# Performance work log

Measured on AMD Instinct MI355X. Metric: run time of the kernel, lower is better.

## Reference

```python
"""One layer of a hybrid decoder trunk: parallel DSA-style sparse attention and RWKV-7 time-mixing branches with a Griffin-style gated merge, then a SwiGLU FFN, a Gemma-3n-style per-layer embedding, and a final RMSNorm.

Inputs:
  x         (BATCH, SEQ, D_MODEL) float32  residual stream
  p         (DEPTH, BATCH, SEQ, D_PLE) float32  per-layer input embeddings
  positions (BATCH, SEQ) int32  rotary positions
  plus all learned parameters, each stacked with a leading DEPTH axis.
Output: (BATCH, SEQ, D_MODEL).
"""
import jax, jax.numpy as jnp
from jax import lax

D_MODEL = 4096
BATCH = 2
SEQ = 8192
DEPTH = 1

N_HEADS_A = 16
HEAD_DIM_A = 128
N_KV_A = 4
D_A = N_HEADS_A * HEAD_DIM_A
KV_DIM = N_KV_A * HEAD_DIM_A
N_HEADS_IDX = 16
HEAD_DIM_IDX = 128
D_IDX_Q = N_HEADS_IDX * HEAD_DIM_IDX
TOPK_MAX = 256
Q_BLOCK = 128
ROPE_THETA = 10000.0
HEAD_DIM_B = 64
D_B = 2048
N_HEADS_B = D_B // HEAD_DIM_B
LORA_DECAY = 96
LORA_A = 96
LORA_GATE = 256
GN_EPS = 64e-5
IN_SIZES = (D_A, KV_DIM, KV_DIM, D_IDX_Q, HEAD_DIM_IDX, N_HEADS_IDX, D_B, D_B, D_B)
D_IN = D_A + 2 * KV_DIM + D_IDX_Q + HEAD_DIM_IDX + N_HEADS_IDX + 3 * D_B
D_FF = ((8 * D_MODEL // 3 + 255) // 256) * 256
D_PLE = 256
RMS_EPS = 1e-6


def _rms(x):
    x32 = x.astype(jnp.float32)
    return (x32 * lax.rsqrt(jnp.mean(x32 * x32, axis=-1, keepdims=True) + RMS_EPS)).astype(x.dtype)


def rmsnorm(x, g):
    return _rms(x) * g


def rope(t, positions):
    d = t.shape[-1]
    inv_freq = ROPE_THETA ** (-jnp.arange(0, d, 2, dtype=jnp.float32) / d)
    ang = positions.astype(jnp.float32)[..., None] * inv_freq
    cos = jnp.cos(ang)[:, :, None, :].astype(t.dtype)
    sin = jnp.sin(ang)[:, :, None, :].astype(t.dtype)
    t1, t2 = t[..., : d // 2], t[..., d // 2:]
    return jnp.concatenate([t1 * cos - t2 * sin, t1 * sin + t2 * cos], axis=-1)


def token_shift(t):
    return jnp.pad(t, ((0, 0), (1, 0), (0, 0)))[:, :-1]


def split_in(proj):
    outs, start = [], 0
    for size in IN_SIZES:
        outs.append(proj[..., start:start + size])
        start += size
    return outs


def dsa_attention(q, k, v, q_idx, k_idx, w_idx):
    """q: (B,S,H,hd); k,v: (B,S,G,hd); q_idx: (B,S,HI,dI); k_idx: (B,S,dI); w_idx: (B,S,HI).
    Indexer I[t,s] = sum_h w[t,h] relu(q_idx[t,h].k_idx[s]); each query keeps top-k causal keys,
    gathers them and runs softmax attention over the gathered set only. Returns (B,S,D_A)."""
    B, S = q.shape[0], q.shape[1]
    topk = min(TOPK_MAX, S // 4)
    nb = S // Q_BLOCK
    key_pos = jnp.arange(S)

    def to_blocks(t):
        return jnp.moveaxis(t.reshape((B, nb, Q_BLOCK) + t.shape[2:]), 1, 0)

    def one_block(args):
        blk, q_blk, qi_blk, wi_blk = args
        q_pos = blk * Q_BLOCK + jnp.arange(Q_BLOCK)
        causal = key_pos[None, :] <= q_pos[:, None]
        logits = jnp.einsum('bqhd,bsd->bqhs', qi_blk, k_idx) * (HEAD_DIM_IDX ** -0.5)
        score = jnp.einsum('bqh,bqhs->bqs', wi_blk, jax.nn.relu(logits)).astype(jnp.float32)
        score = jnp.where(causal[None], score, -jnp.inf)
        _, idx = lax.top_k(score, topk)
        k_sel = jax.vmap(lambda kk, ii: kk[ii])(k, idx)
        v_sel = jax.vmap(lambda vv, ii: vv[ii])(v, idx)
        qg = q_blk.reshape(B, Q_BLOCK, N_KV_A, N_HEADS_A // N_KV_A, HEAD_DIM_A)
        s = jnp.einsum('bqgnd,bqkgd->bqgnk', qg, k_sel).astype(jnp.float32) * (HEAD_DIM_A ** -0.5)
        valid = idx <= q_pos[None, :, None]
        s = jnp.where(valid[:, :, None, None, :], s, -jnp.inf)
        prob = jax.nn.softmax(s, axis=-1).astype(v.dtype)
        o = jnp.einsum('bqgnk,bqkgd->bqgnd', prob, v_sel)
        return o.reshape(B, Q_BLOCK, D_A)

    out = lax.map(one_block, (jnp.arange(nb), to_blocks(q), to_blocks(q_idx), to_blocks(w_idx)))
    return jnp.moveaxis(out, 0, 1).reshape(B, S, D_A)


def rwkv7_time_mix(xn, r, k, v, mu_rkv, mu_wag, w0, w1, w2, a0, a1, a2, g1, g2,
                   k_k, k_a, r_k, ln_w, ln_b):
    """RWKV-7 time mixing. xn: (B,S,D); r,k,v: (B,S,D_B) from the combined projection. Returns (B,S,D_B)."""
    B, S, _ = xn.shape
    dt = xn.dtype
    r = r + (token_shift(r) - r) * mu_rkv[0]
    k = k + (token_shift(k) - k) * mu_rkv[1]
    v = v + (token_shift(v) - v) * mu_rkv[2]
    xx = token_shift(xn) - xn
    xw = xn + xx * mu_wag[0]
    xa = xn + xx * mu_wag[1]
    xg = xn + xx * mu_wag[2]
    w = -jax.nn.softplus(-(w0 + jnp.tanh(xw @ w1) @ w2)) - 0.5
    decay = jnp.exp(-jnp.exp(w.astype(jnp.float32)))
    a = jax.nn.sigmoid(a0 + (xa @ a1) @ a2)
    g = jax.nn.sigmoid(xg @ g1) @ g2
    kk = (k * k_k).astype(jnp.float32).reshape(B, S, N_HEADS_B, HEAD_DIM_B)
    kk = kk / jnp.maximum(jnp.linalg.norm(kk, axis=-1, keepdims=True), 1e-12)
    k = k * (1.0 + (a - 1.0) * k_a)

    def heads(t):
        return jnp.moveaxis(t.astype(jnp.float32).reshape(B, S, N_HEADS_B, HEAD_DIM_B), 1, 0)

    a_h = a.astype(jnp.float32).reshape(B, S, N_HEADS_B, HEAD_DIM_B)
    xs = (heads(r), heads(decay), heads(k), heads(v),
          jnp.moveaxis(-kk, 1, 0), jnp.moveaxis(kk * a_h, 1, 0))

    def step(state, inp):
        r_t, w_t, k_t, v_t, a_t, b_t = inp
        sa = jnp.einsum('bhij,bhj->bhi', state, a_t)
        state = (state * w_t[:, :, None, :] + sa[..., None] * b_t[:, :, None, :]
                 + v_t[..., None] * k_t[:, :, None, :])
        return state, jnp.einsum('bhij,bhj->bhi', state, r_t)

    state0 = jnp.zeros((B, N_HEADS_B, HEAD_DIM_B, HEAD_DIM_B), jnp.float32)
    _, y = lax.scan(step, state0, xs)
    y = jnp.moveaxis(y, 0, 1)
    mu = jnp.mean(y, axis=-1, keepdims=True)
    var = jnp.mean(jnp.square(y - mu), axis=-1, keepdims=True)
    y = ((y - mu) * lax.rsqrt(var + GN_EPS)).reshape(B, S, D_B).astype(dt) * ln_w + ln_b
    rh = r.reshape(B, S, N_HEADS_B, HEAD_DIM_B)
    kh = k.reshape(B, S, N_HEADS_B, HEAD_DIM_B)
    vh = v.reshape(B, S, N_HEADS_B, HEAD_DIM_B)
    bonus = jnp.sum(rh * kh * r_k, axis=-1, keepdims=True) * vh
    return (y + bonus.reshape(B, S, D_B)) * g


def setup_inputs(seed: int = 0) -> dict:
    key = jax.random.key(seed)
    ks = jax.random.split(key, 40)
    L, D = DEPTH, D_MODEL

    def nrm(k, shape, scale):
        return jax.random.normal(k, shape, jnp.float32) * scale

    def uni(k, shape):
        return jax.random.uniform(k, shape, jnp.float32)

    return {
        "x": nrm(ks[0], (BATCH, SEQ, D), 1.0),
        "p": nrm(ks[1], (L, BATCH, SEQ, D_PLE), 1.0),
        "positions": jnp.broadcast_to(jnp.arange(SEQ, dtype=jnp.int32), (BATCH, SEQ)),
        "norm_mix": 1.0 + nrm(ks[2], (L, D), 0.02),
        "w_in": nrm(ks[3], (L, D, D_IN), D ** -0.5),
        "mu_rkv": uni(ks[4], (L, 3, D_B)),
        "mu_wag": uni(ks[5], (L, 3, D)),
        "w0": nrm(ks[6], (L, D_B), 0.5),
        "w1": nrm(ks[7], (L, D, LORA_DECAY), D ** -0.5),
        "w2": nrm(ks[8], (L, LORA_DECAY, D_B), 0.1 * LORA_DECAY ** -0.5),
        "a0": nrm(ks[9], (L, D_B), 0.1),
        "a1": nrm(ks[10], (L, D, LORA_A), D ** -0.5),
        "a2": nrm(ks[11], (L, LORA_A, D_B), 0.1 * LORA_A ** -0.5),
        "g1": nrm(ks[12], (L, D, LORA_GATE), D ** -0.5),
        "g2": nrm(ks[13], (L, LORA_GATE, D_B), LORA_GATE ** -0.5),
        "k_k": 0.85 + nrm(ks[14], (L, D_B), 0.02),
        "k_a": 1.0 + nrm(ks[15], (L, D_B), 0.02),
        "r_k": nrm(ks[16], (L, N_HEADS_B, HEAD_DIM_B), 0.05),
        "ln_w": 1.0 + nrm(ks[17], (L, D_B), 0.02),
        "ln_b": nrm(ks[18], (L, D_B), 0.02),
        "w_pa": nrm(ks[19], (L, D_A, D), D_A ** -0.5),
        "w_pb": nrm(ks[20], (L, D_B, D), D_B ** -0.5),
        "w_gate": nrm(ks[21], (L, D, 2 * D), D ** -0.5),
        "b_gate": nrm(ks[22], (L, 2 * D), 0.02),
        "w_o": nrm(ks[23], (L, D, D), D ** -0.5),
        "norm_ffn": 1.0 + nrm(ks[24], (L, D), 0.02),
        "w_ffn1": nrm(ks[25], (L, D, D_FF), D ** -0.5),
        "w_ffn3": nrm(ks[26], (L, D, D_FF), D ** -0.5),
        "w_ffn2": nrm(ks[27], (L, D_FF, D), D_FF ** -0.5),
        "w_ple_gate": nrm(ks[28], (L, D, D), D ** -0.5),
        "w_ple": nrm(ks[29], (L, D_PLE, D), D_PLE ** -0.5),
        "norm_final": 1.0 + nrm(ks[30], (D,), 0.02),
    }


def reference(x, p, positions, norm_mix, w_in, mu_rkv, mu_wag, w0, w1, w2, a0, a1, a2,
              g1, g2, k_k, k_a, r_k, ln_w, ln_b, w_pa, w_pb, w_gate, b_gate, w_o,
              norm_ffn, w_ffn1, w_ffn3, w_ffn2, w_ple_gate, w_ple, norm_final):
    B, S, _ = x.shape
    h = x
    for i in range(DEPTH):
        xn = rmsnorm(h, norm_mix[i])
        q, k, v, qi, ki, wi, rb, kb, vb = split_in(xn @ w_in[i])
        q = rope(q.reshape(B, S, N_HEADS_A, HEAD_DIM_A), positions)
        k = rope(k.reshape(B, S, N_KV_A, HEAD_DIM_A), positions)
        v = v.reshape(B, S, N_KV_A, HEAD_DIM_A)
        qi = rope(qi.reshape(B, S, N_HEADS_IDX, HEAD_DIM_IDX), positions)
        ki = rope(ki[:, :, None, :], positions)[:, :, 0, :]
        wi = wi * (N_HEADS_IDX ** -0.5)
        y_a = dsa_attention(q, k, v, qi, ki, wi) @ w_pa[i]
        y_b = rwkv7_time_mix(xn, rb, kb, vb, mu_rkv[i], mu_wag[i], w0[i], w1[i], w2[i],
                             a0[i], a1[i], a2[i], g1[i], g2[i], k_k[i], k_a[i], r_k[i],
                             ln_w[i], ln_b[i]) @ w_pb[i]
        gates = jax.nn.sigmoid(xn @ w_gate[i] + b_gate[i])
        g_a, g_b = gates[..., :D_MODEL], gates[..., D_MODEL:]
        h = h + (g_a * y_a + g_b * y_b) @ w_o[i]
        xf = rmsnorm(h, norm_ffn[i])
        h = h + (jax.nn.silu(xf @ w_ffn1[i]) * (xf @ w_ffn3[i])) @ w_ffn2[i]
        h = h + jax.nn.sigmoid(_rms(h) @ w_ple_gate[i]) * (p[i] @ w_ple[i])
    return rmsnorm(h, norm_final)
```

## Files before the change

kernel.hip:

```cpp
#include <hip/hip_runtime.h>
#include <cstdio>
#include <cstdint>
__device__ __forceinline__ int lane_opaque() { int l; asm volatile("v_mbcnt_lo_u32_b32 %0, -1, 0\n\tv_mbcnt_hi_u32_b32 %0, -1, %0" : "=v"(l)); return l; }

namespace pg8 {
#define PG8_LAS __attribute__((address_space(3)))
typedef unsigned short bf16_t;
typedef short bf16x8 __attribute__((ext_vector_type(8)));
typedef float f32x4 __attribute__((ext_vector_type(4)));
typedef unsigned u32x4 __attribute__((ext_vector_type(4)));
constexpr int BM = 256, BK = 64, HALF = 128, HTB = HALF * BK * 2  , STAGE_BYTES = 8 * HTB, NXCD = 8, WGM = 8;

__host__ __device__ __forceinline__ int lds_byte(int r, int c) { const int st = (r >> 4) * 2 + (c >> 5), rr = r & 15, cc = c & 31, ob = rr * 64 + cc * 2; return st * 1024 + (ob ^ (((ob >> 9) & 1) << 5)); }
__host__ __device__ __forceinline__ void stage_rc(int b, int& R, int& C) { const int st = b / 1024, sb = b % 1024, swz = sb ^ (((sb >> 9) & 1) << 5); R = (st >> 1) * 16 + swz / 64; C = (st & 1) * 32 + (swz % 64) / 2; }
__host__ __device__ __forceinline__ int perm32(int rho) { const int n = rho >> 4, i = rho & 15; return 8 * (i >> 2) + 4 * n + (i & 3); }

struct Unit { int pm, pn; };
struct Gemm { const bf16_t* A; const bf16_t* Bt; int M, N, K; };

struct StaticOrder {
    int nM, nN, nwg, G, c;
    __host__ __device__ void init(int M, int N, int G_, int c_) { nM = M / BM; nN = N / BM; nwg = nM * nN; G = G_; c = c_; }
    __host__ __device__ bool next(int i, Unit& u) const {
        const long L = (long)i * G + c; if (L >= nwg) return false;
// ... 615 lines not shown
            epi::unpack8(*(const v4u*)(L + (size_t)m * LORA_LD + ca + j0), c0, c1);
            if ((m & (SEQ - 1)) != 0) epi::unpack8(*(const v4u*)(L + (size_t)(m - 1) * LORA_LD + cbb + j0), p0, p1);
            o0 = c0 + p0; o1 = c1 + p1;
            if (which == 0) {
#pragma unroll
                for (int t = 0; t < 4; ++t) { o0[t] = 1.0f - 2.0f / (__expf(2.0f * o0[t]) + 1.0f); o1[t] = 1.0f - 2.0f / (__expf(2.0f * o1[t]) + 1.0f); } }
            if (which == 2) {
#pragma unroll
                for (int t = 0; t < 4; ++t) { o0[t] = sigmoidf_(o0[t]); o1[t] = sigmoidf_(o1[t]); } }
        }
        *(v4u*)(A + ((size_t)which * M + m) * 256 + j0) = epi::pack8(o0, o1);
    }
}

constexpr int IDX_TS = 272;
constexpr int IDX_TILE_BYTES = 64 * IDX_TS;
constexpr int IDX_HIST_OFF = 2 * IDX_TILE_BYTES;

DI unsigned fkey(float f) { unsigned u = __builtin_bit_cast(unsigned, f); if (u == 0x80000000u) u = 0u; return (u & 0x80000000u) ? ~u : (u | 0x80000000u); }

DI void indexer_unit(unsigned char* ws, LAS unsigned char* lds, int b, int blk, float* scratch, int wave) {
    const int lane = lane_opaque(), tid = wave * 64 + lane;
    const bf16* qi = (const bf16*)(ws + WS_QI); const bf16* ki = (const bf16*)(ws + WS_KI); const float* wi = (const float*)(ws + WS_WI);
    const int t0 = blk * 32, mrow0 = b * SEQ + t0;
    const int r = lane & 31, kh = lane >> 5, aq = (r >> 2) & 1, ah = (r & 3) + 4 * (r >> 3);
    bf16x8 af[2][8]; f32x4 wg[2][4];
#pragma unroll
    for (int rt = 0; rt < 2; ++rt) {
        const bf16* src = qi + (size_t)(mrow0 + 4 * wave + 2 * rt + aq) * DIQ + ah * HDI + 8 * kh;
#pragma unroll
        for (int ks = 0; ks < 8; ++ks) af[rt][ks] = *(const bf16x8*)(src + 16 * ks);
        const float* wsrc = wi + (size_t)(mrow0 + 4 * wave + 2 * rt + kh) * NHI;
#pragma unroll
        for (int j = 0; j < 4; ++j) wg[rt][j] = *(const f32x4*)(wsrc + 4 * j) * 0.08838834764831845f;
    }
    const int nk = (t0 + 32 + 63) >> 6;
    const int lkey = tid >> 3, lpart = tid & 7;
    const bf16* kbase = ki + (size_t)(b * SEQ) * HDI;
    v4u st0, st1;
    { const v4u* g = (const v4u*)(kbase + (size_t)lkey * HDI + lpart * 16); st0 = g[0]; st1 = g[1]; }
    __syncthreads();
    { LAS v4u* d = (LAS v4u*)(lds + lkey * IDX_TS + lpart * 32); d[0] = st0; d[1] = st1; }
    __syncthreads();
#pragma unroll
    for (int rt = 0; rt < 2; ++rt) {
#pragma unroll
        for (int ks = 0; ks < 8; ++ks) asm volatile("; pin %0" : "+v"(af[rt][ks]));
#pragma unroll
        for (int j = 0; j < 4; ++j) asm volatile("; pin %0" : "+v"(wg[rt][j])); }
    for (int kt = 0; kt < nk; ++kt) {
        if (kt + 1 < nk) { const v4u* g = (const v4u*)(kbase + (size_t)((kt + 1) * 64 + lkey) * HDI + lpart * 16); st0 = g[0]; st1 = g[1]; }
        const LAS unsigned char* tb = lds + (kt & 1) * IDX_TILE_BYTES;
#pragma unroll
        for (int ct = 0; ct < 2; ++ct) {
            bf16x8 bfr[8];
#pragma unroll
            for (int ks = 0; ks < 8; ++ks) bfr[ks] = *(const LAS bf16x8*)(tb + (32 * ct + r) * IDX_TS + (16 * ks + 8 * kh) * 2);
#pragma unroll
            for (int rt = 0; rt < 2; ++rt) {
                f32x16 c;
#pragma unroll
                for (int j = 0; j < 16; ++j) c[j] = 0.f;
#pragma unroll
                for (int ks = 0; ks < 8; ++ks) c = __builtin_amdgcn_mfma_f32_32x32x16_bf16(af[rt][ks], bfr[ks], c, 0, 0, 0);
                float s = 0.f;
#pragma unroll
                for (int j = 0; j < 16; ++j) s += wg[rt][j >> 2][j & 3] * __builtin_amdgcn_fmed3f(c[j], 0.f, 3.0e38f);
                scratch[(size_t)(4 * wave + 2 * rt + kh) * SEQ + kt * 64 + 32 * ct + r] = s;
            }
        }
        if (kt + 1 < nk) { LAS v4u* d = (LAS v4u*)(lds + ((kt + 1) & 1) * IDX_TILE_BYTES + lkey * IDX_TS + lpart * 32); d[0] = st0; d[1] = st1; }
        asm volatile("s_waitcnt lgkmcnt(0)" ::: "memory"); __builtin_amdgcn_s_barrier(); asm volatile("" ::: "memory");
    }
}

DI void select_unit(unsigned char* ws, LAS unsigned char* lds, int b, int blk, const float* scratch, int wave) {
    int* idx = (int*)(ws + WS_IDX);
    LAS unsigned* hist = (LAS unsigned*)(lds + IDX_HIST_OFF + wave * 8192);
    for (int qq = 0; qq < 4; ++qq) {
        const int lane = lane_opaque(); const unsigned long long lt_mask = (1ull << lane) - 1ull;
        const int ql = wave * 4 + qq, t = blk * 32 + ql, n = t + 1;
        const float* sc = scratch + (size_t)ql * SEQ; int* out = idx + (size_t)(b * SEQ + t) * TOPK;
        if (n <= TOPK) { for (int e = lane; e < TOPK; e += 64) out[e] = (e < n) ? e : 0; continue; }
        const int n4 = (n + 3) >> 2;
        v4u key[32];
#pragma unroll
        for (int j = 0; j < 32; ++j) { key[j] = (v4u){0u, 0u, 0u, 0u};
            if (64 * j < n4) { const int gi = 64 * j + lane; if (gi < n4) { const f32x4 v = *(const f32x4*)(sc + 4 * gi); const int e0 = 4 * gi;
                key[j].x = fkey(v[0]); key[j].y = (e0 + 1 < n) ? fkey(v[1]) : 0u; key[j].z = (e0 + 2 < n) ? fkey(v[2]) : 0u; key[j].w = (e0 + 3 < n) ? fkey(v[3]) : 0u; } } }
        unsigned prefix = 0u, pmask = 0u; int kk = TOPK;
        for (int pass = 0; pass < 4; ++pass) {
            const int shift = 24 - 8 * pass;
#pragma unroll
            for (int z = 0; z < 8; ++z) *(LAS v4u*)(hist + 4 * (lane + 64 * z)) = (v4u){0u, 0u, 0u, 0u};
            LAS unsigned* hc = hist + 256 * (lane & 7);
#pragma unroll
            for (int j = 0; j < 32; ++j) if (64 * j < n4) {
#pragma unroll
                for (int c = 0; c < 4; ++c) { const unsigned u = key[j][c]; if ((u & pmask) == prefix) __hip_atomic_fetch_add(hc + ((u >> shift) & 255u), 1u, __ATOMIC_RELAXED, __HIP_MEMORY_SCOPE_WORKGROUP); } }
            LDS_WAIT(); asm volatile("" ::: "memory");
            v4u hs = {0u, 0u, 0u, 0u};
#pragma unroll
            for (int z = 0; z < 8; ++z) hs += *(const LAS v4u*)(hist + 256 * z + 4 * lane);
            const int c0 = (int)hs.x, c1 = (int)hs.y, c2 = (int)hs.z, c3 = (int)hs.w;
            const int T = c0 + c1 + c2 + c3; int S = T;
#pragma unroll
            for (int o = 1; o < 64; o <<= 1) { const int v = __shfl_down(S, o); if (lane + o < 64) S += v; }
            const int E = S - T;
            const bool found = (E < kk) && (kk <= S);
            int d = 0, knew = 0;
            if (found) { int run = E;
                if (run + c3 >= kk) { d = 4 * lane + 3; knew = kk - run; } else { run += c3;
                if (run + c2 >= kk) { d = 4 * lane + 2; knew = kk - run; } else { run += c2;
                if (run + c1 >= kk) { d = 4 * lane + 1; knew = kk - run; } else { run += c1; d = 4 * lane; knew = kk - run; } } } }
            const unsigned long long fm = __ballot(found); const int src = fm ? (int)__builtin_ctzll(fm) : 0;
            d = __shfl(d, src); knew = __shfl(knew, src);
            prefix |= ((unsigned)d) << shift; pmask |= 0xffu << shift; kk = knew;
            asm volatile("" ::: "memory");
        }
        int pos = 0, eqt = 0;
#pragma unroll
        for (int j = 0; j < 32; ++j) if (64 * j < n4) {
            bool eq[4], gt[4]; unsigned long long em[4]; int eq_before = eqt;
#pragma unroll
            for (int c = 0; c < 4; ++c) { const unsigned u = key[j][c]; eq[c] = (u == prefix); gt[c] = (u > prefix); em[c] = __ballot(eq[c]); eq_before += __builtin_popcountll(em[c] & lt_mask); }
            bool take[4]; unsigned long long tm[4]; int tk_before = pos, run_eq = eq_before;
#pragma unroll
            for (int c = 0; c < 4; ++c) { take[c] = gt[c] || (eq[c] && run_eq < kk); run_eq += eq[c] ? 1 : 0; tm[c] = __ballot(take[c]); tk_before += __builtin_popcountll(tm[c] & lt_mask); }
            int slot = tk_before;
#pragma unroll
            for (int c = 0; c < 4; ++c) { if (take[c]) { if (slot < TOPK) out[slot] = 256 * j + 4 * lane + c; ++slot; } }
#pragma unroll
            for (int c = 0; c < 4; ++c) { pos += __builtin_popcountll(tm[c]); eqt += __builtin_popcountll(em[c]); }
        }
    }
}

DI void indexer_phase(unsigned char* ws, LAS unsigned char* lds, int wave) {
    float* scratch = (float*)(ws + WS_SCORE) + (size_t)blockIdx.x * 32 * SEQ;
    for (int pr = blockIdx.x; pr < 256; pr += gridDim.x) {
        const int b = pr >> 7, j = pr & 127;
        for (int half = 0; half < 2; ++half) { const int blk = half ? 255 - j : j;
            indexer_unit(ws, lds, b, blk, scratch, wave);
            VM_WAIT(); __syncthreads();
#ifndef REP_SEL
#define REP_SEL 1
#endif
            for (int rs_ = 0; rs_ < REP_SEL; ++rs_) select_unit(ws, lds, b, blk, scratch, wave);
            VM_WAIT(); __syncthreads(); }
    }
}

typedef int v4i __attribute__((ext_vector_type(4)));
DI void attn_worker(unsigned char* ws, LAS unsigned char* lds, LAS unsigned* qctr, int wave, int lane) {
    const bf16* q = (const bf16*)(ws + WS_Q); const bf16* kbuf = (const bf16*)(ws + WS_K); const bf16* vbuf = (const bf16*)(ws + WS_V);
    const int* idx = (const int*)(ws + WS_IDX); bf16* ao = (bf16*)(ws + WS_AO);
    LAS int* idl = (LAS int*)(lds + wave * 5120); LAS float* pl = (LAS float*)(lds + wave * 5120 + 1024);
    const int G = gridDim.x, bg = blockIdx.x & 7, b = bg >> 2, g = bg & 3;
    const int nbk = (G - bg + 7) >> 3, rank = blockIdx.x >> 3, nq = (SEQ - rank + nbk - 1) / nbk;
    const int kr = lane & 15, kq = lane >> 4;
    const int kg = lane >> 4, dg = lane & 15;
    const bf16* kbase = kbuf + (size_t)(b * SEQ) * KVD + g * 128 + 8 * kq;
    const bf16* vbase = vbuf + (size_t)(b * SEQ) * KVD + g * 128 + 8 * dg;
    for (;;) {
        unsigned qi_ = 0u; if (lane == 0) qi_ = __hip_atomic_fetch_add(qctr, 1u, __ATOMIC_RELAXED, __HIP_MEMORY_SCOPE_WORKGROUP);
        const int qn = __builtin_amdgcn_readfirstlane((int)qi_); if (qn >= nq) break;
        const int t = rank + nbk * qn;
        const int mq = b * SEQ + t, nvalid = (t + 1 < TOPK) ? t + 1 : TOPK;
#pragma unroll
        for (int c = 0; c < 4; ++c) idl[lane + 64 * c] = idx[(size_t)mq * TOPK + lane + 64 * c];
        bf16x8 qf[4];
#pragma unroll
        for (int ks = 0; ks < 4; ++ks) { if (kr < 4) qf[ks] = *(const bf16x8*)(q + (size_t)mq * DA + (4 * g + kr) * 128 + 32 * ks + 8 * kq); else qf[ks] = (bf16x8){0, 0, 0, 0, 0, 0, 0, 0}; }
        LDS_WAIT(); asm volatile("" ::: "memory");
        int kidx[16];
#pragma unroll
        for (int kt = 0; kt < 16; ++kt) kidx[kt] = idl[64 * (kr >> 2) + 4 * kt + (kr & 3)];
        f32x4 s[16];
#pragma unroll
        for (int grp = 0; grp < 4; ++grp) {
            bf16x8 kf[4][4];
#pragma unroll
            for (int j = 0; j < 4; ++j) { const bf16* kp = kbase + (size_t)kidx[4 * grp + j] * KVD;
#pragma unroll
                for (int ks = 0; ks < 4; ++ks) kf[j][ks] = *(const bf16x8*)(kp + 32 * ks); }
#pragma unroll
            for (int j = 0; j < 4; ++j) { f32x4 a = {0.f, 0.f, 0.f, 0.f};
#pragma unroll
                for (int ks = 0; ks < 4; ++ks) a = __builtin_amdgcn_mfma_f32_16x16x32_bf16(kf[j][ks], qf[ks], a, 0, 0, 0);
                s[4 * grp + j] = a; }
        }
        float mx = -3.0e38f;
#pragma unroll
        for (int kt = 0; kt < 16; ++kt)
#pragma unroll
            for (int e = 0; e < 4; ++e) { const bool ok = (64 * kq + 4 * kt + e) < nvalid; s[kt][e] = ok ? s[kt][e] * 0.08838834764831845f : -3.0e38f; mx = fmaxf(mx, s[kt][e]); }
        mx = fmaxf(mx, __shfl_xor(mx, 16)); mx = fmaxf(mx, __shfl_xor(mx, 32));
        float sum = 0.f;
#pragma unroll
        for (int kt = 0; kt < 16; ++kt)
#pragma unroll
            for (int e = 0; e < 4; ++e) { const bool ok = (64 * kq + 4 * kt + e) < nvalid; const float p = ok ? __expf(s[kt][e] - mx) : 0.f; s[kt][e] = p; sum += p; }
        sum += __shfl_xor(sum, 16); sum += __shfl_xor(sum, 32);
        const float inv = 1.0f / sum;
        if (kr < 4) {
#pragma unroll
            for (int kt = 0; kt < 16; ++kt) *(LAS f32x4*)(pl + kr * 256 + 64 * kq + 4 * kt) = s[kt] * inv; }
        LDS_WAIT(); asm volatile("" ::: "memory");
        f32x2 acc[4][4];
#pragma unroll
        for (int h = 0; h < 4; ++h)
#pragma unroll
            for (int d = 0; d < 4; ++d) acc[h][d] = (f32x2){0.f, 0.f};
#pragma unroll
        for (int ch = 0; ch < 4; ++ch) {
            v4i ix[4];
#pragma unroll
            for (int j = 0; j < 4; ++j) ix[j] = *(const LAS v4i*)(idl + 64 * kg + 16 * ch + 4 * j);
            v4u vv[16];
#pragma unroll
            for (int j = 0; j < 16; ++j) vv[j] = *(const v4u*)(vbase + (size_t)ix[j >> 2][j & 3] * KVD);
            f32x4 pp[4][4];
#pragma unroll
            for (int h = 0; h < 4; ++h)
#pragma unroll
                for (int j = 0; j < 4; ++j) pp[h][j] = *(const LAS f32x4*)(pl + h * 256 + 64 * kg + 16 * ch + 4 * j);
#pragma unroll
            for (int j = 0; j < 16; ++j) {
                const f32x2 v0 = {bf_lo(vv[j].x), bf_hi(vv[j].x)}, v1 = {bf_lo(vv[j].y), bf_hi(vv[j].y)}, v2 = {bf_lo(vv[j].z), bf_hi(vv[j].z)}, v3 = {bf_lo(vv[j].w), bf_hi(vv[j].w)};
#pragma unroll
                for (int h = 0; h < 4; ++h) { const float p = pp[h][j >> 2][j & 3]; const f32x2 p2 = {p, p};
                    acc[h][0] += p2 * v0; acc[h][1] += p2 * v1; acc[h][2] += p2 * v2; acc[h][3] += p2 * v3; }
            }
        }
#pragma unroll
        for (int h = 0; h < 4; ++h)
#pragma unroll
            for (int d = 0; d < 4; ++d) {
                acc[h][d][0] += __shfl_xor(acc[h][d][0], 16); acc[h][d][1] += __shfl_xor(acc[h][d][1], 16);
                acc[h][d][0] += __shfl_xor(acc[h][d][0], 32); acc[h][d][1] += __shfl_xor(acc[h][d][1], 32); }
        if (kg == 0) {
#pragma unroll
            for (int h = 0; h < 4; ++h) { v4u w; w.x = pk2(acc[h][0][0], acc[h][0][1]); w.y = pk2(acc[h][1][0], acc[h][1][1]); w.z = pk2(acc[h][2][0], acc[h][2][1]); w.w = pk2(acc[h][3][0], acc[h][3][1]);
                *(v4u*)(ao + (size_t)mq * DA + (4 * g + h) * 128 + 8 * dg) = w; } }
        LDS_WAIT(); asm volatile("" ::: "memory");
    }
}

constexpr int SC_STEPS = 32, SC_STEP_BYTES = 1344, SC_BUF_BYTES = SC_STEPS * SC_STEP_BYTES;
constexpr int SC_Y_OFF = 2 * SC_BUF_BYTES;

template <int CTRL> DI float dpp_add(float x) { return x + __builtin_bit_cast(float, __builtin_amdgcn_update_dpp(0, __builtin_bit_cast(int, x), CTRL, 0xf, 0xf, false)); }
DI float red16(float x) { x = dpp_add<0xB1>(x); x = dpp_add<0x4E>(x); x = dpp_add<0x141>(x); x = dpp_add<0x140>(x); return x; }

struct ScanRaw { v2u rc, rp, kc, kp, vc, vp, ac; f32x4 dc; };
struct ScanConst { f32x4 mu_r, mu_k, mu_v, kkw, kaw, rkw; };
DI f32x4 bf4(const v2u& w) { f32x4 r; r[0] = bf_lo(w.x); r[1] = bf_hi(w.x); r[2] = bf_lo(w.y); r[3] = bf_hi(w.y); return r; }

DI void scan_issue(ScanRaw& R, const unsigned char* ws, int b, int h, int t, int cg) {
    const bf16* rb = (const bf16*)(ws + WS_RB); const bf16* kb = (const bf16*)(ws + WS_KB); const bf16* vb = (const bf16*)(ws + WS_VB);
    const float* decay = (const float*)(ws + WS_DECAY); const bf16* av = (const bf16*)(ws + WS_AOUT);
    const size_t o = (size_t)(b * SEQ + t) * DB + h * HDB + 4 * cg;
    R.rc = *(const v2u*)(rb + o); R.kc = *(const v2u*)(kb + o); R.vc = *(const v2u*)(vb + o); R.dc = *(const f32x4*)(decay + o); R.ac = *(const v2u*)(av + o);
    if (t > 0) { R.rp = *(const v2u*)(rb + o - DB); R.kp = *(const v2u*)(kb + o - DB); R.vp = *(const v2u*)(vb + o - DB); }
    else { R.rp = (v2u){0u, 0u}; R.kp = (v2u){0u, 0u}; R.vp = (v2u){0u, 0u}; }
}
DI void scan_emit(const ScanRaw& R, const ScanConst& C, LAS float* sb, int cg, int qr, float* bonus_dst) {
    const f32x4 rc = bf4(R.rc), rp = bf4(R.rp), kc = bf4(R.kc), kp = bf4(R.kp), vc = bf4(R.vc), vp = bf4(R.vp), a = bf4(R.ac);
    const f32x4 r1 = rc + (rp - rc) * C.mu_r, k0 = kc + (kp - kc) * C.mu_k, v1 = vc + (vp - vc) * C.mu_v;
    const f32x4 kkv = k0 * C.kkw;
    const float nrm = sqrtf(red16((kkv[0] * kkv[0] + kkv[1] * kkv[1]) + (kkv[2] * kkv[2] + kkv[3] * kkv[3])));
    const f32x4 kkn = kkv * (1.0f / fmaxf(nrm, 1e-12f));
    const f32x4 k1 = k0 * (1.0f + (a - 1.0f) * C.kaw);
    const f32x4 rk = r1 * k1 * C.rkw;
    const float bc = red16((rk[0] + rk[1]) + (rk[2] + rk[3]));
    *(LAS f32x4*)(sb + 4 * cg) = R.dc; *(LAS f32x4*)(sb + 64 + 4 * cg) = -kkn; *(LAS f32x4*)(sb + 128 + 4 * cg) = kkn * a;
    *(LAS f32x4*)(sb + 192 + 4 * cg) = k1; *(LAS f32x4*)(sb + 256 + 4 * cg) = r1;
    if ((cg >> 2) == qr) *(LAS f32x4*)(sb + 320 + 4 * (cg & 3)) = v1;
    if (bonus_dst != nullptr && cg == 0) *bonus_dst = bc;
}
DI float red8(float x) { x = dpp_add<0xB1>(x); x = dpp_add<0x4E>(x); x = dpp_add<0x141>(x); return x; }
struct ScanVec { f32x4 w0, w1, a0, a1, b0, b1, k0, k1, r0, r1; float v; };
DI void scan_ld(ScanVec& V, const LAS float* sb, int cg, int vrow) {
    V.w0 = *(const LAS f32x4*)(sb + 8 * cg); V.w1 = *(const LAS f32x4*)(sb + 8 * cg + 4); V.a0 = *(const LAS f32x4*)(sb + 64 + 8 * cg); V.a1 = *(const LAS f32x4*)(sb + 64 + 8 * cg + 4);
    V.b0 = *(const LAS f32x4*)(sb + 128 + 8 * cg); V.b1 = *(const LAS f32x4*)(sb + 128 + 8 * cg + 4); V.k0 = *(const LAS f32x4*)(sb + 192 + 8 * cg); V.k1 = *(const LAS f32x4*)(sb + 192 + 8 * cg + 4);
    V.r0 = *(const LAS f32x4*)(sb + 256 + 8 * cg); V.r1 = *(const LAS f32x4*)(sb + 256 + 8 * cg + 4); V.v = sb[320 + vrow];
}
DI float scan_step(f32x4& s0, f32x4& s1, const ScanVec& V) {
    const f32x4 t0 = s0 * V.w0 + V.k0 * V.v, t1 = s1 * V.w1 + V.k1 * V.v;
    const f32x4 p = s0 * V.a0 + s1 * V.a1;
    const float sa = red8((p[0] + p[1]) + (p[2] + p[3]));
    s0 = t0 + V.b0 * sa; s1 = t1 + V.b1 * sa;
    const f32x4 q = s0 * V.r0 + s1 * V.r1;
    return red8((q[0] + q[1]) + (q[2] + q[3]));
}
DI void lds_signal(LAS unsigned* p, int lane) { asm volatile("s_waitcnt lgkmcnt(0)" ::: "memory"); if (lane == 0) __hip_atomic_fetch_add(p, 1u, __ATOMIC_RELAXED, __HIP_MEMORY_SCOPE_WORKGROUP); }
DI void lds_wait_ge(LAS unsigned* p, unsigned v) {
    unsigned spins = 0;
    while ((unsigned)__builtin_amdgcn_readfirstlane(__hip_atomic_load(p, __ATOMIC_RELAXED, __HIP_MEMORY_SCOPE_WORKGROUP)) < v) { __builtin_amdgcn_s_sleep(1); if (++spins > (1u << 24)) break; }
    asm volatile("" ::: "memory");
}
constexpr int SC_YW_OFF = 2 * SC_BUF_BYTES;
constexpr int SC_NSCAN = 2, SC_NLOAD = 2;

DI void scan_task(const float* const* in, unsigned char* ws, float* y, LAS unsigned char* lds, LAS unsigned* ctr, int task, int wave, int lane) {
    float* bonus = (float*)(ws + WS_BONUS);
    constexpr int NCHUNK = SEQ / SC_STEPS;
    const int bh = task >> 2, qr = task & 3, b = bh >> 5, h = bh & 31;
    if (wave < SC_NSCAN) {
        const int rl = lane >> 3, cg = lane & 7, vrow = 8 * wave + rl;
        f32x4 s0 = {0.f, 0.f, 0.f, 0.f}, s1 = s0;
        LAS float* yb = (LAS float*)(lds + SC_YW_OFF + wave * 1024);
        for (int c = 0; c < NCHUNK; ++c) {
            lds_wait_ge(ctr, (unsigned)(c + 1)); lds_wait_ge(ctr + 1, (unsigned)(c + 1));
            const LAS unsigned char* buf = lds + (c & 1) * SC_BUF_BYTES;
            ScanVec A, B; scan_ld(A, (const LAS float*)buf, cg, vrow);
#pragma unroll 2
            for (int s = 0; s < SC_STEPS; s += 2) {
                scan_ld(B, (const LAS float*)(buf + (s + 1) * SC_STEP_BYTES), cg, vrow);
                const float y0 = scan_step(s0, s1, A);
                if (s + 2 < SC_STEPS) scan_ld(A, (const LAS float*)(buf + (s + 2) * SC_STEP_BYTES), cg, vrow);
                const float y1 = scan_step(s0, s1, B);
                if (cg == 0) { yb[s * 8 + rl] = y0; yb[(s + 1) * 8 + rl] = y1; }
            }
            lds_signal(ctr + 2 + wave, lane);
            { const int s = lane >> 1, hf = lane & 1, t = c * SC_STEPS + s;
              *(f32x4*)(y + (size_t)(b * SEQ + t) * DB + h * HDB + 16 * qr + 8 * wave + 4 * hf) = *(const LAS f32x4*)(yb + s * 8 + 4 * hf); }
            asm volatile("s_waitcnt lgkmcnt(0)" ::: "memory");
        }
    } else if (wave < SC_NSCAN + SC_NLOAD) {
        const int lw = wave - SC_NSCAN, rl = lane >> 4, cg = lane & 15, col0 = h * HDB + 4 * cg;
        ScanConst C; C.mu_r = *(const f32x4*)(in[I_MU_RKV] + col0); C.mu_k = *(const f32x4*)(in[I_MU_RKV] + DB + col0); C.mu_v = *(const f32x4*)(in[I_MU_RKV] + 2 * DB + col0);
        C.kkw = *(const f32x4*)(in[I_KK] + col0); C.kaw = *(const f32x4*)(in[I_KA] + col0); C.rkw = *(const f32x4*)(in[I_RK] + col0);
        ScanRaw R[4];
#pragma unroll
        for (int p = 0; p < 4; ++p) scan_issue(R[p], ws, b, h, 4 * (lw + 2 * p) + rl, cg);
        for (int c = 0; c < NCHUNK; ++c) {
            if (c >= 2) { lds_wait_ge(ctr + 2, (unsigned)(c - 1)); lds_wait_ge(ctr + 3, (unsigned)(c - 1)); }
            LAS float* base = (LAS float*)(lds + (c & 1) * SC_BUF_BYTES); const int t0 = c * SC_STEPS;
#pragma unroll
            for (int p = 0; p < 4; ++p) { const int st = 4 * (lw + 2 * p) + rl;
                scan_emit(R[p], C, base + st * (SC_STEP_BYTES / 4), cg, qr, qr == 0 ? bonus + (size_t)(b * SEQ + t0 + st) * NHB + h : nullptr);
                if (c + 1 < NCHUNK) scan_issue(R[p], ws, b, h, t0 + SC_STEPS + st, cg); }
            lds_signal(ctr + lw, lane);
        }
    }
}

constexpr int ATT_LDS_OFF = 90112;
DI void scan_attn_phase(const float* const* in, unsigned char* ws, float* y, LAS unsigned char* lds, LAS unsigned* ctr, int wave, int lane) {
    bool first = true;
    for (int task = blockIdx.x; task < BATCH * NHB * 4 || first; task += gridDim.x) {
        __syncthreads();
        if (wave == 0 && lane < 8) ctr[lane] = 0u;
        __syncthreads();
        if (task < BATCH * NHB * 4) scan_task(in, ws, y, lds, ctr, task, wave, lane);
        if (first) attn_worker(ws, lds + ATT_LDS_OFF, ctr + 4, wave, lane);
        first = false;
    }
}

DI void gn_phase(const float* const* in, unsigned char* ws, const float* y, int gw, int NGW, int lane) {
    const bf16* vb = (const bf16*)(ws + WS_VB); const bf16* gout = (const bf16*)(ws + WS_GOUT);
    const float* bonus = (const float*)(ws + WS_BONUS); bf16* ro = (bf16*)(ws + WS_AO) + (size_t)M * DB;
    const int per = (M * 8 + NGW - 1) / NGW, it0 = gw * per, it1 = (it0 + per < M * 8) ? it0 + per : M * 8;
    const int hh = lane >> 4, cg = lane & 15;
#pragma unroll 2
    for (int it = it0; it < it1; ++it) {
        const int m = it >> 3, h = (it & 7) * 4 + hh, col = h * HDB + 4 * cg; const size_t o = (size_t)m * DB + col;
        const f32x4 yv = *(const f32x4*)(y + o);
        const f32x4 vc = bf4(*(const v2u*)(vb + o)), g4 = bf4(*(const v2u*)(gout + o));
        f32x4 vp = {0.f, 0.f, 0.f, 0.f}; if (m & (SEQ - 1)) vp = bf4(*(const v2u*)(vb + o - DB));
        const float bc = bonus[(size_t)m * NHB + h];
        const f32x4 lw = *(const f32x4*)(in[I_LNW] + col), lb = *(const f32x4*)(in[I_LNB] + col), muv = *(const f32x4*)(in[I_MU_RKV] + 2 * DB + col);
        const float mean = red16((yv[0] + yv[1]) + (yv[2] + yv[3])) * (1.0f / 64.0f); const f32x4 d = yv - mean;
        const float var = red16((d[0] * d[0] + d[1] * d[1]) + (d[2] * d[2] + d[3] * d[3])) * (1.0f / 64.0f);
        const f32x4 yn = d * (1.0f / sqrtf(var + GN_EPS)) * lw + lb;
        const f32x4 v1 = vc + (vp - vc) * muv;
        const f32x4 res = (yn + v1 * bc) * g4;
        v2u w; w.x = pk2(res[0], res[1]); w.y = pk2(res[2], res[3]);
        *(v2u*)(ro + o) = w;
    }
}

DI void final_phase(const float* const* in, unsigned char* ws, float* out, int gw, int NGW, int lane) {
    const float* ss3 = (const float*)(ws + SS3_OFF); const float* nf = in[I_NORM_FINAL];
    for (int m = gw; m < M; m += NGW) { const float r = 1.0f / sqrtf(ss3[m] * (1.0f / D) + RMS_EPS);
        GAS f32x4* o = (GAS f32x4*)(out + (size_t)m * D) + lane; const GAS f32x4* g = (const GAS f32x4*)nf + lane;
#pragma unroll 4
        for (int j = 0; j < 16; ++j) { f32x4 v = o[64 * j]; const f32x4 gg = g[64 * j]; v = v * r * gg; o[64 * j] = v; } }
}

#ifndef MK_N_LAUNCHES
#define MK_N_LAUNCHES 1
#endif
constexpr int N_PHASES = 13;
#ifndef REP_P2
#define REP_P2 1
#endif
#ifndef REP_P3
#define REP_P3 1
#endif
#ifndef REP_P6
#define REP_P6 1
#endif
#ifndef REP_P7
#define REP_P7 1
#endif
#ifndef REP_P10
#define REP_P10 1
#endif
#ifndef REP_C
#define REP_C 1
#endif
#ifndef PG8_SP2
#define PG8_SP2 true
#endif
#ifndef PG8_ALIGN
#define PG8_ALIGN true
#endif

__global__ void __launch_bounds__(NWAVES * 64, 2) hybrid_fwd(Args args) {
    extern __shared__ __attribute__((aligned(16))) unsigned char lds_raw[];
    LAS unsigned char* lds = (LAS unsigned char*)lds_raw;
    volatile LAS unsigned* MISC = (volatile LAS unsigned*)(lds + MISC_OFF);
    const int wave = __builtin_amdgcn_readfirstlane(threadIdx.x >> 6);
    const int G = gridDim.x, gw = blockIdx.x * NWAVES + wave, NGW = G * NWAVES;
    unsigned char* ws = args.ws; const float* const* in = args.in;
    { const int tid0 = wave * 64 + lane_opaque(); for (int u = tid0; u < (LDS_BYTES - LDSCTL_OFF) / 4; u += NWAVES * 64) ((LAS unsigned*)(lds + LDSCTL_OFF))[u] = 0u; }
    __syncthreads();
    unsigned* ctl = (unsigned*)(ws + WS_CTL);
    XcdBarrier bar; bar.bar = ctl + CW_BAR; bar.x = 0; bar.st = nullptr;
    const bool multi = (args.ph_hi - args.ph_lo) > 1;
    if (multi) bar = xcd_barrier_post(ctl + CW_BAR, MISC + 8, wave == 0 && lane_opaque() == 0);
    const int lo = args.ph_lo, hi = args.ph_hi;
#ifndef PHASE_MASK
#define PHASE_MASK 0x3fff
#endif
#define IN(k) ((((PHASE_MASK) >> (k)) & 1) && lo <= (k) && (k) < hi)
#define SEAM(k) do { if (IN(k) && IN((k) + 1)) xcd_barrier(bar, wave == 0 && lane_opaque() == 0); } while (0)
#define LANE lane_opaque()
    LAS unsigned* scr = (LAS unsigned*)(lds + RING_OFF + wave * 16384);

    if (IN(0)) { const int lane = LANE; for (int rep = 0; rep < REP_C; ++rep) { convert_set_a(in, ws, scr, gw, NGW, lane); prologue_rows(in, ws, gw, NGW, lane); } }
    SEAM(0);
    if (IN(1)) {
        pg8::Gemm g{(const bf16*)(ws + WS_XB), (const bf16*)(ws + WS_WCAT), M, NCAT, D}; pg8::StaticOrder S; S.init(M, NCAT, G, (int)blockIdx.x);
        epi::InProj E{(bf16*)(ws + WS_Q), (bf16*)(ws + WS_K), (bf16*)(ws + WS_V), (bf16*)(ws + WS_QI), (bf16*)(ws + WS_KI), (bf16*)(ws + WS_RB), (bf16*)(ws + WS_KB), (bf16*)(ws + WS_VB),
                      (bf16*)(ws + WS_LORA), (bf16*)(ws + WS_GATES), (float*)(ws + WS_WI), (const float*)(ws + WS_RSTDX), (const float*)(ws + WS_RCOS), (const float*)(ws + WS_RSIN)};
        pg8::gemm_phase<epi::InProj, pg8::StaticOrder, PG8_ALIGN, PG8_SP2>(lds + RING_OFF, g, S, E, wave);
    }
    SEAM(1);
    if (IN(2)) { for (int rep = 0; rep < REP_P2; ++rep) indexer_phase(ws, lds + RING_OFF, wave); }
    SEAM(2);
    if (IN(4)) build_alora(ws, blockIdx.x * (NWAVES * 64) + wave * 64 + LANE, G * NWAVES * 64);
    SEAM(4);
    if (IN(5)) {
        int k256 = 256; asm volatile("" : "+s"(k256));
        pg8::Gemm g{(const bf16*)(ws + WS_ALORA), (const bf16*)(ws + WS_WL2), 3 * M, 3 * DB, k256}; epi::Stack3Order S{G, (int)blockIdx.x};
        epi::LoraUp E{(float*)(ws + WS_DECAY), (bf16*)(ws + WS_AOUT), (bf16*)(ws + WS_GOUT), in[I_W0], in[I_A0]};
        pg8::gemm_phase<epi::LoraUp, epi::Stack3Order, PG8_ALIGN, PG8_SP2>(lds + RING_OFF, g, S, E, wave);
    }
    SEAM(5);
    if (IN(6)) { for (int rep = 0; rep < REP_P6; ++rep) scan_attn_phase(in, ws, args.out, lds + RING_OFF, (LAS unsigned*)(lds + MISC_OFF + 64), wave, LANE); }
    SEAM(6);
    if (IN(7)) { for (int rep = 0; rep < REP_P7; ++rep) gn_phase(in, ws, args.out, gw, NGW, LANE); }
    if (IN(7)) { const int lane = LANE; __syncthreads(); for (int rep = 0; rep < REP_C; ++rep) convert_set_b(in, ws, scr, gw, NGW, lane); }
    SEAM(7);
    if (IN(8)) {
        pg8::Gemm g{(const bf16*)(ws + WS_AO), (const bf16*)(ws + WS_WPAB), 2 * M, 2 * D, DA}; epi::ChainOrder S; S.so.init(M, D, G, (int)blockIdx.x);
        epi::GateMix E{(const bf16*)(ws + WS_GATES), in[I_BGATE], (bf16*)(ws + WS_MIX)};
        pg8::gemm_phase<epi::GateMix, epi::ChainOrder, PG8_ALIGN, PG8_SP2>(lds + RING_OFF, g, S, E, wave);
    }
    SEAM(8);
    if (IN(9)) {
        pg8::Gemm g{(const bf16*)(ws + WS_MIX), (const bf16*)(ws + WS_WO), M, D, D}; pg8::StaticOrder S; S.init(M, D, G, (int)blockIdx.x);
        epi::Resid E{in[I_X], args.out, (bf16*)(ws + WS_H1B), (float*)(ws + SS1_OFF)};
        pg8::gemm_phase<epi::Resid, pg8::StaticOrder, PG8_ALIGN, PG8_SP2>(lds + RING_OFF, g, S, E, wave);
    }
    SEAM(9);
    if (IN(10)) {
        pg8::Gemm g{(const bf16*)(ws + WS_H1B), (const bf16*)(ws + WS_W13), M, N13, D}; pg8::StaticOrder S; S.init(M, N13, G, (int)blockIdx.x);
        epi::FfnUp E{(const float*)(ws + SS1_OFF), (bf16*)(ws + WS_U)};
        pg8::gemm_phase<epi::FfnUp, pg8::StaticOrder, PG8_ALIGN, PG8_SP2>(lds + RING_OFF, g, S, E, wave);
#if REP_P10 > 1
        pg8::gemm_phase<epi::FfnUp, pg8::StaticOrder, PG8_ALIGN, PG8_SP2>(lds + RING_OFF, g, S, E, wave);
#endif
    }
    SEAM(10);
    if (IN(11)) {
        { pg8::Gemm g{(const bf16*)(ws + WS_U), (const bf16*)(ws + WS_W2), M, D, DFF}; pg8::StaticOrder S; S.init(M, D, G, (int)blockIdx.x);
          epi::Resid E{args.out, args.out, (bf16*)(ws + WS_H2B), (float*)(ws + SS2_OFF)};
          pg8::gemm_phase<epi::Resid, pg8::StaticOrder, PG8_ALIGN, PG8_SP2>(lds + RING_OFF, g, S, E, wave); }
        { int k256 = 256; asm volatile("" : "+s"(k256));
          pg8::Gemm g{(const bf16*)(ws + WS_PB), (const bf16*)(ws + WS_WPLE), M, D, k256}; pg8::StaticOrder S; S.init(M, D, G, (int)blockIdx.x);
          epi::StoreBf E{(bf16*)(ws + WS_PP), D};
          pg8::gemm_phase<epi::StoreBf, pg8::StaticOrder, PG8_ALIGN, PG8_SP2>(lds + RING_OFF, g, S, E, wave); }
    }
    SEAM(11);
    if (IN(12)) {
        pg8::Gemm g{(const bf16*)(ws + WS_H2B), (const bf16*)(ws + WS_WPG), M, D, D}; pg8::StaticOrder S; S.init(M, D, G, (int)blockIdx.x);
        epi::PleGate E{args.out, (const bf16*)(ws + WS_PP), (const float*)(ws + SS2_OFF), (float*)(ws + SS3_OFF)};
        pg8::gemm_phase<epi::PleGate, pg8::StaticOrder, PG8_ALIGN, PG8_SP2>(lds + RING_OFF, g, S, E, wave);
    }
    SEAM(12);
    if (IN(13)) final_phase(in, ws, args.out, gw, NGW, LANE);
#undef IN
#undef SEAM
#undef LANE
}
// ... 25 lines not shown
```

Measured before the change: 10.13 ms.

## Software-pipeline gathered K/V loads and prefetch next query in sparse attention worker

Restructures the sparse attention worker loop so the next query's top-k indices and Q fragments are prefetched while the current query is processed. It also replaces the grouped K and V gather loops with triple-buffered rolling prefetches, two keys or eight value rows ahead, separated by compiler fences. The aim is to hide global gather latency behind MFMA and FMA work. In exchange it raises register pressure (three-slot kf/vv buffers), which may lower occupancy. Lane IDs are now obtained through an opaque asm so the compiler cannot fold them, and the counter reset becomes two vector LDS stores.

Measured after the change: 10.11 ms. About the same (-0.2%).

```diff
diff --git a/kernel.hip b/kernel.hip
--- a/kernel.hip
+++ b/kernel.hip
@@ -791,7 +791,9 @@
 }
 
 typedef int v4i __attribute__((ext_vector_type(4)));
-DI void attn_worker(unsigned char* ws, LAS unsigned char* lds, LAS unsigned* qctr, int wave, int lane) {
+#define ATT_FENCE() asm volatile("" ::: "memory")
+DI void attn_worker(unsigned char* ws, LAS unsigned char* lds, LAS unsigned* qctr, int wave) {
+    const int lane = lane_opaque();
     const bf16* q = (const bf16*)(ws + WS_Q); const bf16* kbuf = (const bf16*)(ws + WS_K); const bf16* vbuf = (const bf16*)(ws + WS_V);
     const int* idx = (const int*)(ws + WS_IDX); bf16* ao = (bf16*)(ws + WS_AO);
     LAS int* idl = (LAS int*)(lds + wave * 5120); LAS float* pl = (LAS float*)(lds + wave * 5120 + 1024);
@@ -801,34 +803,59 @@
     const int kg = lane >> 4, dg = lane & 15;
     const bf16* kbase = kbuf + (size_t)(b * SEQ) * KVD + g * 128 + 8 * kq;
     const bf16* vbase = vbuf + (size_t)(b * SEQ) * KVD + g * 128 + 8 * dg;
-    for (;;) {
-        unsigned qi_ = 0u; if (lane == 0) qi_ = __hip_atomic_fetch_add(qctr, 1u, __ATOMIC_RELAXED, __HIP_MEMORY_SCOPE_WORKGROUP);
-        const int qn = __builtin_amdgcn_readfirstlane((int)qi_); if (qn >= nq) break;
-        const int t = rank + nbk * qn;
-        const int mq = b * SEQ + t, nvalid = (t + 1 < TOPK) ? t + 1 : TOPK;
-#pragma unroll
-        for (int c = 0; c < 4; ++c) idl[lane + 64 * c] = idx[(size_t)mq * TOPK + lane + 64 * c];
-        bf16x8 qf[4];
-#pragma unroll
-        for (int ks = 0; ks < 4; ++ks) { if (kr < 4) qf[ks] = *(const bf16x8*)(q + (size_t)mq * DA + (4 * g + kr) * 128 + 32 * ks + 8 * kq); else qf[ks] = (bf16x8){0, 0, 0, 0, 0, 0, 0, 0}; }
-        LDS_WAIT(); asm volatile("" ::: "memory");
+    int qn; { unsigned v_ = 0u; if (lane == 0) v_ = __hip_atomic_fetch_add(qctr, 1u, __ATOMIC_RELAXED, __HIP_MEMORY_SCOPE_WORKGROUP); qn = __builtin_amdgcn_readfirstlane((int)v_); }
+    int ixg[4]; bf16x8 qf[4];
+    if (qn < nq) { const int mq = b * SEQ + rank + nbk * qn;
+#pragma unroll
+        for (int c = 0; c < 4; ++c) ixg[c] = idx[(size_t)mq * TOPK + lane + 64 * c];
+#pragma unroll
+        for (int ks = 0; ks < 4; ++ks) { if (kr < 4) qf[ks] = *(const bf16x8*)(q + (size_t)mq * DA + (4 * g + kr) * 128 + 32 * ks + 8 * kq); else qf[ks] = (bf16x8){0, 0, 0, 0, 0, 0, 0, 0}; } }
+    while (qn < nq) {
+        const int t = rank + nbk * qn, mq = b * SEQ + t, nvalid = (t + 1 < TOPK) ? t + 1 : TOPK;
+#pragma unroll
+        for (int c = 0; c < 4; ++c) idl[lane + 64 * c] = ixg[c];
+        LDS_WAIT(); ATT_FENCE();
+        int qn2; { unsigned v_ = 0u; if (lane == 0) v_ = __hip_atomic_fetch_add(qctr, 1u, __ATOMIC_RELAXED, __HIP_MEMORY_SCOPE_WORKGROUP); qn2 = __builtin_amdgcn_readfirstlane((int)v_); }
+        if (qn2 < nq) { const int mq2 = b * SEQ + rank + nbk * qn2;
+#pragma unroll
+            for (int c = 0; c < 4; ++c) ixg[c] = idx[(size_t)mq2 * TOPK + lane + 64 * c]; }
+        ATT_FENCE();
         int kidx[16];
 #pragma unroll
         for (int kt = 0; kt < 16; ++kt) kidx[kt] = idl[64 * (kr >> 2) + 4 * kt + (kr & 3)];
-        f32x4 s[16];
-#pragma unroll
-        for (int grp = 0; grp < 4; ++grp) {
-            bf16x8 kf[4][4];
-#pragma unroll
-            for (int j = 0; j < 4; ++j) { const bf16* kp = kbase + (size_t)kidx[4 * grp + j] * KVD;
-#pragma unroll
-                for (int ks = 0; ks < 4; ++ks) kf[j][ks] = *(const bf16x8*)(kp + 32 * ks); }
-#pragma unroll
-            for (int j = 0; j < 4; ++j) { f32x4 a = {0.f, 0.f, 0.f, 0.f};
-#pragma unroll
-                for (int ks = 0; ks < 4; ++ks) a = __builtin_amdgcn_mfma_f32_16x16x32_bf16(kf[j][ks], qf[ks], a, 0, 0, 0);
-                s[4 * grp + j] = a; }
+        f32x4 s[16]; bf16x8 kf[3][2][4];
+#pragma unroll
+        for (int hg = 0; hg < 2; ++hg) {
+#pragma unroll
+            for (int j = 0; j < 2; ++j) { const bf16* kp = kbase + (size_t)kidx[2 * hg + j] * KVD;
+#pragma unroll
+                for (int ks = 0; ks < 4; ++ks) kf[hg][j][ks] = *(const bf16x8*)(kp + 32 * ks); }
+            ATT_FENCE(); }
+#pragma unroll
+        for (int hg = 0; hg < 8; ++hg) {
+            if (hg + 2 < 8) {
+#pragma unroll
+                for (int j = 0; j < 2; ++j) { const bf16* kp = kbase + (size_t)kidx[2 * (hg + 2) + j] * KVD;
+#pragma unroll
+                    for (int ks = 0; ks < 4; ++ks) kf[(hg + 2) % 3][j][ks] = *(const bf16x8*)(kp + 32 * ks); }
+                ATT_FENCE(); }
+#pragma unroll
+            for (int j = 0; j < 2; ++j) { f32x4 a = {0.f, 0.f, 0.f, 0.f};
+#pragma unroll
+                for (int ks = 0; ks < 4; ++ks) a = __builtin_amdgcn_mfma_f32_16x16x32_bf16(kf[hg % 3][j][ks], qf[ks], a, 0, 0, 0);
+                s[2 * hg + j] = a; }
         }
+        if (qn2 < nq && kr < 4) { const int mq2 = b * SEQ + rank + nbk * qn2;
+#pragma unroll
+            for (int ks = 0; ks < 4; ++ks) qf[ks] = *(const bf16x8*)(q + (size_t)mq2 * DA + (4 * g + kr) * 128 + 32 * ks + 8 * kq); }
+        ATT_FENCE();
+        v4i ix[3][2]; v4u vv[3][8];
+#pragma unroll
+        for (int ch = 0; ch < 2; ++ch) {
+            ix[ch][0] = *(const LAS v4i*)(idl + 64 * kg + 8 * ch); ix[ch][1] = *(const LAS v4i*)(idl + 64 * kg + 8 * ch + 4);
+#pragma unroll
+            for (int j = 0; j < 8; ++j) vv[ch][j] = *(const v4u*)(vbase + (size_t)ix[ch][j >> 2][j & 3] * KVD);
+            ATT_FENCE(); }
         float mx = -3.0e38f;
 #pragma unroll
         for (int kt = 0; kt < 16; ++kt)
@@ -845,28 +872,25 @@
         if (kr < 4) {
 #pragma unroll
             for (int kt = 0; kt < 16; ++kt) *(LAS f32x4*)(pl + kr * 256 + 64 * kq + 4 * kt) = s[kt] * inv; }
-        LDS_WAIT(); asm volatile("" ::: "memory");
+        LDS_WAIT(); ATT_FENCE();
         f32x2 acc[4][4];
 #pragma unroll
         for (int h = 0; h < 4; ++h)
 #pragma unroll
             for (int d = 0; d < 4; ++d) acc[h][d] = (f32x2){0.f, 0.f};
 #pragma unroll
-        for (int ch = 0; ch < 4; ++ch) {
-            v4i ix[4];
-#pragma unroll
-            for (int j = 0; j < 4; ++j) ix[j] = *(const LAS v4i*)(idl + 64 * kg + 16 * ch + 4 * j);
-            v4u vv[16];
-#pragma unroll
-            for (int j = 0; j < 16; ++j) vv[j] = *(const v4u*)(vbase + (size_t)ix[j >> 2][j & 3] * KVD);
-            f32x4 pp[4][4];
-#pragma unroll
-            for (int h = 0; h < 4; ++h)
-#pragma unroll
-                for (int j = 0; j < 4; ++j) pp[h][j] = *(const LAS f32x4*)(pl + h * 256 + 64 * kg + 16 * ch + 4 * j);
-#pragma unroll
-            for (int j = 0; j < 16; ++j) {
-                const f32x2 v0 = {bf_lo(vv[j].x), bf_hi(vv[j].x)}, v1 = {bf_lo(vv[j].y), bf_hi(vv[j].y)}, v2 = {bf_lo(vv[j].z), bf_hi(vv[j].z)}, v3 = {bf_lo(vv[j].w), bf_hi(vv[j].w)};
+        for (int ch = 0; ch < 8; ++ch) {
+            if (ch + 2 < 8) { const int c2 = (ch + 2) % 3;
+                ix[c2][0] = *(const LAS v4i*)(idl + 64 * kg + 8 * (ch + 2)); ix[c2][1] = *(const LAS v4i*)(idl + 64 * kg + 8 * (ch + 2) + 4);
+#pragma unroll
+                for (int j = 0; j < 8; ++j) vv[c2][j] = *(const v4u*)(vbase + (size_t)ix[c2][j >> 2][j & 3] * KVD);
+                ATT_FENCE(); }
+            f32x4 pp[4][2];
+#pragma unroll
+            for (int h = 0; h < 4; ++h) { pp[h][0] = *(const LAS f32x4*)(pl + h * 256 + 64 * kg + 8 * ch); pp[h][1] = *(const LAS f32x4*)(pl + h * 256 + 64 * kg + 8 * ch + 4); }
+#pragma unroll
+            for (int j = 0; j < 8; ++j) { const v4u w = vv[ch % 3][j];
+                const f32x2 v0 = {bf_lo(w.x), bf_hi(w.x)}, v1 = {bf_lo(w.y), bf_hi(w.y)}, v2 = {bf_lo(w.z), bf_hi(w.z)}, v3 = {bf_lo(w.w), bf_hi(w.w)};
 #pragma unroll
                 for (int h = 0; h < 4; ++h) { const float p = pp[h][j >> 2][j & 3]; const f32x2 p2 = {p, p};
                     acc[h][0] += p2 * v0; acc[h][1] += p2 * v1; acc[h][2] += p2 * v2; acc[h][3] += p2 * v3; }
@@ -882,7 +906,8 @@
 #pragma unroll
             for (int h = 0; h < 4; ++h) { v4u w; w.x = pk2(acc[h][0][0], acc[h][0][1]); w.y = pk2(acc[h][1][0], acc[h][1][1]); w.z = pk2(acc[h][2][0], acc[h][2][1]); w.w = pk2(acc[h][3][0], acc[h][3][1]);
                 *(v4u*)(ao + (size_t)mq * DA + (4 * g + h) * 128 + 8 * dg) = w; } }
-        LDS_WAIT(); asm volatile("" ::: "memory");
+        LDS_WAIT(); ATT_FENCE();
+        qn = qn2;
     }
 }
 
@@ -942,7 +967,8 @@
 constexpr int SC_YW_OFF = 2 * SC_BUF_BYTES;
 constexpr int SC_NSCAN = 2, SC_NLOAD = 2;
 
-DI void scan_task(const float* const* in, unsigned char* ws, float* y, LAS unsigned char* lds, LAS unsigned* ctr, int task, int wave, int lane) {
+DI void scan_task(const float* const* in, unsigned char* ws, float* y, LAS unsigned char* lds, LAS unsigned* ctr, int task, int wave) {
+    const int lane = lane_opaque();
     float* bonus = (float*)(ws + WS_BONUS);
     constexpr int NCHUNK = SEQ / SC_STEPS;
     const int bh = task >> 2, qr = task & 3, b = bh >> 5, h = bh & 31;
@@ -991,10 +1017,10 @@
     bool first = true;
     for (int task = blockIdx.x; task < BATCH * NHB * 4 || first; task += gridDim.x) {
         __syncthreads();
-        if (wave == 0 && lane < 8) ctr[lane] = 0u;
+        if (wave == 0 && lane_opaque() == 0) { ((LAS v4u*)ctr)[0] = (v4u){0u, 0u, 0u, 0u}; ((LAS v4u*)ctr)[1] = (v4u){0u, 0u, 0u, 0u}; }
         __syncthreads();
-        if (task < BATCH * NHB * 4) scan_task(in, ws, y, lds, ctr, task, wave, lane);
-        if (first) attn_worker(ws, lds + ATT_LDS_OFF, ctr + 4, wave, lane);
+        if (task < BATCH * NHB * 4) scan_task(in, ws, y, lds, ctr, task, wave);
+        if (first) attn_worker(ws, lds + ATT_LDS_OFF, ctr + 4, wave);
         first = false;
     }
 }
```
